# Performance work log

Hardware: AMD Instinct MI355X
Metric: run time of the kernel (lower is better)

## Reference

```python
"""Bidirectional hybrid encoder trunk: DEPTH parallel-head-group layers.

Each layer: sandwich RMSNorm around ONE mixer sub-layer in which a single combined
input projection feeds three parallel head groups (2-D neighbourhood attention,
chunked gMLP spatial gating, Conformer convolution module). Each group is
multiplied by its own SiLU gate path, the groups are concatenated and passed
through ONE output projection.

Inputs:  x (BATCH, SEQ, D_MODEL) float32 plus per-layer parameters stacked on a
         leading DEPTH axis.
Output:  (BATCH, SEQ, D_MODEL)
"""
import jax, jax.numpy as jnp
from jax import lax
import numpy as np

D_MODEL = 2048
BATCH = 4
SEQ = 2048
DEPTH = 2

GRID_W = 64
WIN_H_MAX = 8
WIN_W = 16
A_HEAD_DIM = 128
D_A = D_MODEL // 2
A_HEADS = D_A // A_HEAD_DIM
CHUNK = 128
D_B = D_MODEL // 4
B_GROUPS = 4
B_GROUP_DIM = D_B // B_GROUPS
D_C = D_MODEL // 4
CONV_W = 31
D_MIX = D_A + D_B + D_C
SPLIT_SIZES = [D_A] * 4 + [D_B] * 3 + [D_C] * 3
D_IN = sum(SPLIT_SIZES)
EPS = 1e-6


def rms_norm(x, g):
    xf = x.astype(jnp.float32)
    y = xf * lax.rsqrt(jnp.mean(xf * xf, axis=-1, keepdims=True) + EPS)
    return (y * g.astype(jnp.float32)).astype(x.dtype)


def layer_norm(x, g, b):
    xf = x.astype(jnp.float32)
    mu = jnp.mean(xf, axis=-1, keepdims=True)
    xc = xf - mu
    var = jnp.mean(xc * xc, axis=-1, keepdims=True)
    y = xc * lax.rsqrt(var + EPS) * g.astype(jnp.float32) + b.astype(jnp.float32)
    return y.astype(x.dtype)


def neighbourhood_attention(q, k, v, rpb):
    """q,k,v: (B, T, D_A); rpb: (A_HEADS, 2*WIN_H_MAX-1, 2*WIN_W-1). Returns (B, T, D_A)."""
    bsz, t, _ = q.shape
    rows = t // GRID_W
    kh = min(WIN_H_MAX, rows)

    def to_grid(z):
        return z.reshape(bsz, rows, GRID_W, A_HEADS, A_HEAD_DIM).transpose(0, 3, 1, 2, 4)

    qg = to_grid(q) * (A_HEAD_DIM ** -0.5)
    kg = to_grid(k)
    vg = to_grid(v)
    cols = np.arange(GRID_W)
    col_start = np.clip(cols - WIN_W // 2, 0, GRID_W - WIN_W)
    col_idx = col_start[:, None] + np.arange(WIN_W)[None, :]
    dc = col_idx - cols[:, None] + (WIN_W - 1)
    rpb_f = rpb.astype(jnp.float32)

    def one_row(r):
        rs = jnp.clip(r - kh // 2, 0, rows - kh)
        k_rows = lax.dynamic_slice_in_dim(kg, rs, kh, axis=2)
        v_rows = lax.dynamic_slice_in_dim(vg, rs, kh, axis=2)
        k_win = k_rows[:, :, :, col_idx, :]
        v_win = v_rows[:, :, :, col_idx, :]
        q_row = lax.dynamic_index_in_dim(qg, r, axis=2, keepdims=False)
        s = jnp.einsum('bhwd,bhiwjd->bhwij', q_row, k_win).astype(jnp.float32)
        dr = rs + jnp.arange(kh) - r + (WIN_H_MAX - 1)
        bias = rpb_f[:, dr][:, :, dc].transpose(0, 2, 1, 3)
        s = s + bias[None]
        p = jax.nn.softmax(s.reshape(bsz, A_HEADS, GRID_W, kh * WIN_W), axis=-1)
        p = p.reshape(bsz, A_HEADS, GRID_W, kh, WIN_W).astype(v.dtype)
        return jnp.einsum('bhwij,bhiwjd->bhwd', p, v_win)

    out = lax.map(one_row, jnp.arange(rows))
    return out.transpose(1, 0, 3, 2, 4).reshape(bsz, t, D_A)


def spatial_gating(u, v, ln_g, ln_b, w_s, b_s):
    """gMLP spatial gating unit over chunks of CHUNK positions. u,v: (B,T,D_B)."""
    bsz, t, _ = u.shape
    u = jax.nn.gelu(u, approximate=False)
    v = layer_norm(jax.nn.gelu(v, approximate=False), ln_g, ln_b)
    vc = v.reshape(bsz, t // CHUNK, CHUNK, B_GROUPS, B_GROUP_DIM)
    s = jnp.einsum('gts,bnsgc->bntgc', w_s, vc) + b_s.T[None, None, :, :, None]
    return u * s.reshape(bsz, t, D_B)


def conformer_conv(a, b, conv_w, conv_b, ln_g, ln_b, pw_w, pw_b):
    """GLU -> centred depthwise conv (width CONV_W) -> channel norm -> swish -> pointwise."""
    h = a * jax.nn.sigmoid(b)
    h = lax.conv_general_dilated(
        h, conv_w, window_strides=(1,), padding=[(CONV_W // 2, CONV_W // 2)],
        dimension_numbers=('NWC', 'WIO', 'NWC'), feature_group_count=D_C) + conv_b
    h = jax.nn.silu(layer_norm(h, ln_g, ln_b))
    return h @ pw_w + pw_b


def setup_inputs(seed: int = 0) -> dict:
    key = jax.random.key(seed)
    ks = jax.random.split(key, 16)
    f32 = jnp.float32
    nrm = lambda k, shape, s: jax.random.normal(k, shape, f32) * s
    return {
        'x': nrm(ks[0], (BATCH, SEQ, D_MODEL), 1.0),
        'pre_norm_g': 1.0 + nrm(ks[1], (DEPTH, D_MODEL), 0.02),
        'w_in': nrm(ks[2], (DEPTH, D_MODEL, D_IN), D_MODEL ** -0.5),
        'attn_rpb': nrm(ks[3], (DEPTH, A_HEADS, 2 * WIN_H_MAX - 1, 2 * WIN_W - 1), 0.1),
        'sgu_ln_g': 1.0 + nrm(ks[4], (DEPTH, D_B), 0.02),
        'sgu_ln_b': nrm(ks[5], (DEPTH, D_B), 0.01),
        'sgu_w': nrm(ks[6], (DEPTH, B_GROUPS, CHUNK, CHUNK), CHUNK ** -0.5),
        'sgu_b': 1.0 + nrm(ks[7], (DEPTH, B_GROUPS, CHUNK), 0.01),
        'conv_w': nrm(ks[8], (DEPTH, CONV_W, 1, D_C), CONV_W ** -0.5),
        'conv_b': nrm(ks[9], (DEPTH, D_C), 0.01),
        'conv_ln_g': 1.0 + nrm(ks[10], (DEPTH, D_C), 0.02),
        'conv_ln_b': nrm(ks[11], (DEPTH, D_C), 0.01),
        'conv_pw_w': nrm(ks[12], (DEPTH, D_C, D_C), D_C ** -0.5),
        'conv_pw_b': nrm(ks[13], (DEPTH, D_C), 0.01),
        'w_out': nrm(ks[14], (DEPTH, D_MIX, D_MODEL), D_MIX ** -0.5),
        'post_norm_g': 1.0 + nrm(ks[15], (DEPTH, D_MODEL), 0.02),
    }


def reference(x, pre_norm_g, w_in, attn_rpb, sgu_ln_g, sgu_ln_b, sgu_w, sgu_b,
              conv_w, conv_b, conv_ln_g, conv_ln_b, conv_pw_w, conv_pw_b,
              w_out, post_norm_g):
    offsets = np.cumsum(SPLIT_SIZES)[:-1].tolist()
    for l in range(DEPTH):
        h = rms_norm(x, pre_norm_g[l])
        z = h @ w_in[l]
        q, k, v, g_a, u_b, v_b, g_b, a_c, b_c, g_c = jnp.split(z, offsets, axis=-1)
        y_a = neighbourhood_attention(q, k, v, attn_rpb[l]) * jax.nn.silu(g_a)
        y_b = spatial_gating(u_b, v_b, sgu_ln_g[l], sgu_ln_b[l], sgu_w[l], sgu_b[l]) * jax.nn.silu(g_b)
        y_c = conformer_conv(a_c, b_c, conv_w[l], conv_b[l], conv_ln_g[l], conv_ln_b[l],
                             conv_pw_w[l], conv_pw_b[l]) * jax.nn.silu(g_c)
        y = jnp.concatenate([y_a, y_b, y_c], axis=-1) @ w_out[l]
        x = x + rms_norm(y, post_norm_g[l])
    return x
```

## Files before the change

kernel.hip:

```cpp
#include <hip/hip_runtime.h>
#include <hip/hip_cooperative_groups.h>
#include <cstdio>
namespace cg = cooperative_groups;

#define LAS __attribute__((address_space(3)))
typedef unsigned short bf16_t;
typedef short bf16x8 __attribute__((ext_vector_type(8)));
typedef float f32x4 __attribute__((ext_vector_type(4)));
typedef float f32x2 __attribute__((ext_vector_type(2)));
typedef unsigned u32x4 __attribute__((ext_vector_type(4)));
typedef unsigned u32x2 __attribute__((ext_vector_type(2)));

constexpr int DM = 2048, NB = 4, SEQ = 2048, MTOK = NB * SEQ, DEPTH = 2;
constexpr int DIN = 7168, DMIX = 2048;
constexpr int OFF_Q = 0, OFF_K = 1024, OFF_V = 2048, OFF_GA = 3072, OFF_UB = 4096, OFF_VB = 4608, OFF_GB = 5120, OFF_AC = 5632, OFF_BC = 6144, OFF_GC = 6656;
constexpr float EPS = 1e-6f;

constexpr size_t MiB = 1u << 20;
constexpr size_t WS_WIN = 0;
constexpr size_t WS_WOUT = 56 * MiB;
constexpr size_t WS_PW = 72 * MiB;
constexpr size_t WS_SGW = 73 * MiB;
constexpr size_t WS_SSQ = 74 * MiB;
constexpr size_t WS_CTL = 75 * MiB;
// ... 79 lines not shown
                for (int bj = 0; bj < 2; ++bj)
#pragma unroll
                    for (int n = 0; n < 2; ++n) { const f32x4 v = acc[ai][bj][m][n]; *(f32x4*)(rowp + bj * HALF + n * 16) = v; s += (v[0] * v[0] + v[1] * v[1]) + (v[2] * v[2] + v[3] * v[3]); }
                s += __shfl_xor(s, 16); s += __shfl_xor(s, 32);
                if (fq == 0) ssq[(size_t)row * 32 + u.pn * 4 + wc] = s; }
    }
};

template <class Epi, class Sched>
__device__ __forceinline__ void gemm_phase(LAS unsigned char* lds, const Gemm g, const Sched& S, const Epi& E) {
    int tid = threadIdx.x; asm volatile("" : "+v"(tid));
    const int wid = __builtin_amdgcn_readfirstlane(tid >> 6), lane = tid & 63, wr = wid >> 2, wc = wid & 3, fr = lane & 15, fq = lane >> 4;
    const int K = g.K, nt = K / BK;
    unsigned voffA[2], voffB[2];
#pragma unroll
    for (int i = 0; i < 2; ++i) { int R, C; stage_rc(tid * 16 + i * 8192, R, C); const int Rb = Epi::PERM ? ((R & ~31) + perm32(R & 31)) : R;
        voffA[i] = (unsigned)(R * K + C) * 2u; voffB[i] = (unsigned)(Rb * K + C) * 2u; }
    const size_t kstep = (size_t)(BK * 2);
    const size_t hstep = (size_t)HALF * K * 2;
    const size_t tstep = 2 * hstep;
    const unsigned ldsw = (unsigned)wid * 1024u;
    const int aoff = lds_byte(wr * 64 + fr, fq * 8), boff = lds_byte(wc * 32 + fr, fq * 8);
#define PG8_SA(b, h) (((b) * 2 + (h)) * HTB)
#define PG8_SB(b, h) ((4 + (b) * 2 + (h)) * HTB)
#define PG8_STAGE(bufoff, gbase, voff) do { _Pragma("unroll") for (int _i = 0; _i < 2; ++_i) \
        __builtin_amdgcn_global_load_lds((const unsigned*)((const char*)(gbase) + (voff)[_i]), (LAS unsigned*)(lds + (bufoff) + ldsw + _i * 8192), 16, 0, 0); } while (0)
#define PG8_LDA(dst, b, h) do { _Pragma("unroll") for (int m = 0; m < 4; ++m) _Pragma("unroll") for (int k = 0; k < 2; ++k) dst[m][k] = *(const LAS bf16x8*)(lds + PG8_SA(b, h) + aoff + m * 2048 + k * 1024); } while (0)
#define PG8_LDB(dst, b, h) do { _Pragma("unroll") for (int n = 0; n < 2; ++n) _Pragma("unroll") for (int k = 0; k < 2; ++k) dst[n][k] = *(const LAS bf16x8*)(lds + PG8_SB(b, h) + boff + n * 2048 + k * 1024); } while (0)
#define PG8_MMA(ai, bj, At, Bt) do { __builtin_amdgcn_s_setprio(1); _Pragma("unroll") for (int m = 0; m < 4; ++m) _Pragma("unroll") for (int n = 0; n < 2; ++n) _Pragma("unroll") for (int k = 0; k < 2; ++k) \
        acc[ai][bj][m][n] = __builtin_amdgcn_mfma_f32_16x16x32_bf16(Bt[n][k], At[m][k], acc[ai][bj][m][n], 0, 0, 0); __builtin_amdgcn_s_setprio(0); } while (0)
#define PG8_WAIT_V(n) asm volatile("s_waitcnt vmcnt(" #n ")" ::: "memory")
#define PG8_WAIT_L(n) asm volatile("s_waitcnt lgkmcnt(" #n ")" ::: "memory")
#define PG8_BAR __builtin_amdgcn_s_barrier()
#define PG8_SCHED __builtin_amdgcn_sched_barrier(0)
    Unit cur, nxt; int ui = 0;
    if (!S.next(0, cur)) return;
    f32x4 acc[2][2][4][2];
#pragma unroll
    for (int a = 0; a < 2; ++a)
#pragma unroll
        for (int b = 0; b < 2; ++b)
#pragma unroll
            for (int m = 0; m < 4; ++m)
#pragma unroll
                for (int n = 0; n < 2; ++n) acc[a][b][m][n] = (f32x4){0.f, 0.f, 0.f, 0.f};
    bf16x8 At[4][2], B0[2][2], B1[2][2];
    const char* cA = (const char*)g.A + (size_t)cur.pm * tstep; const char* cB = (const char*)g.Bt + (size_t)cur.pn * tstep;
    S.a_ready(cur);
    PG8_STAGE(PG8_SB(0, 0), cB, voffB); PG8_STAGE(PG8_SA(0, 0), cA, voffA); PG8_STAGE(PG8_SB(0, 1), cB + hstep, voffB); PG8_STAGE(PG8_SA(0, 1), cA + hstep, voffA);
    if (wr == 1) PG8_BAR;
    PG8_WAIT_V(4); PG8_BAR;
    PG8_STAGE(PG8_SB(1, 0), cB + kstep, voffB); PG8_STAGE(PG8_SA(1, 0), cA + kstep, voffA); PG8_STAGE(PG8_SB(1, 1), cB + hstep + kstep, voffB);
    PG8_WAIT_V(6); PG8_BAR;
    for (;;) {
        const bool has_next = S.next(ui + 1, nxt);
        const char* nA = has_next ? (const char*)g.A + (size_t)nxt.pm * tstep : cA; const char* nB = has_next ? (const char*)g.Bt + (size_t)nxt.pn * tstep : cB;
        for (int t = 0; t < nt; t += 2) {
            const bool last = (t == nt - 2);
            const char* a1 = cA + (size_t)(t + 1) * kstep;
            const char* a2 = last ? nA : cA + (size_t)(t + 2) * kstep; const char* b2 = last ? nB : cB + (size_t)(t + 2) * kstep;
            const char* a3 = a2 + kstep; const char* b3 = b2 + kstep;
            if (last && has_next) S.a_ready(nxt);
            PG8_LDB(B0, 0, 0); PG8_SCHED; PG8_LDA(At, 0, 0); PG8_STAGE(PG8_SA(1, 1), a1 + hstep, voffA);
            PG8_WAIT_L(8); PG8_BAR; PG8_WAIT_L(0); PG8_MMA(0, 0, At, B0); PG8_BAR; PG8_SCHED;
            PG8_LDB(B1, 0, 1); PG8_STAGE(PG8_SB(0, 0), b2, voffB);
            PG8_BAR; PG8_WAIT_L(0); PG8_MMA(0, 1, At, B1); PG8_BAR;
            PG8_LDA(At, 0, 1); PG8_STAGE(PG8_SA(0, 0), a2, voffA);
            PG8_BAR; PG8_WAIT_L(0); PG8_MMA(1, 0, At, B0); PG8_BAR; PG8_SCHED;
            PG8_STAGE(PG8_SB(0, 1), b2 + hstep, voffB);
            PG8_WAIT_V(6); PG8_BAR; PG8_MMA(1, 1, At, B1); PG8_BAR;
            PG8_LDB(B0, 1, 0); PG8_SCHED; PG8_LDA(At, 1, 0); PG8_STAGE(PG8_SA(0, 1), a2 + hstep, voffA);
            PG8_WAIT_L(8); PG8_BAR; PG8_WAIT_L(0); PG8_MMA(0, 0, At, B0); PG8_BAR; PG8_SCHED;
            PG8_LDB(B1, 1, 1); PG8_STAGE(PG8_SB(1, 0), b3, voffB);
            PG8_BAR; PG8_WAIT_L(0); PG8_MMA(0, 1, At, B1); PG8_BAR;
            PG8_LDA(At, 1, 1); PG8_STAGE(PG8_SA(1, 0), a3, voffA);
            PG8_BAR; PG8_WAIT_L(0); PG8_MMA(1, 0, At, B0); PG8_BAR; PG8_SCHED;
            PG8_STAGE(PG8_SB(1, 1), b3 + hstep, voffB);
            PG8_WAIT_V(6); PG8_BAR; PG8_MMA(1, 1, At, B1); PG8_BAR;
        }
        E(acc, cur, wr, wc, fr, fq); S.done(cur);
        if (!has_next) break;
#pragma unroll
        for (int a = 0; a < 2; ++a)
#pragma unroll
            for (int b = 0; b < 2; ++b)
#pragma unroll
                for (int m = 0; m < 4; ++m)
#pragma unroll
                    for (int n = 0; n < 2; ++n) acc[a][b][m][n] = (f32x4){0.f, 0.f, 0.f, 0.f};
        cur = nxt; cA = nA; cB = nB; ++ui;
    }
    PG8_WAIT_V(0);
    if (wr == 0) PG8_BAR;
    PG8_BAR;
#undef PG8_SA
#undef PG8_SB
#undef PG8_STAGE
#undef PG8_LDA
#undef PG8_LDB
#undef PG8_MMA
#undef PG8_WAIT_V
#undef PG8_WAIT_L
#undef PG8_BAR
#undef PG8_SCHED
}
}

__device__ __forceinline__ void p0_transpose_item(const float* W, int K, int N, bf16_t* WT, LAS float* scr, int item, int lane) {
    const int nblk = N / 32, kb = item / nblk, nb = item % nblk, k0 = 64 * kb, n0 = 32 * nb;
    float tv[32];
#pragma unroll
    for (int i = 0; i < 32; ++i) { const int kk = 2 * i + (lane >> 5); tv[i] = W[(size_t)(k0 + kk) * N + n0 + (lane & 31)]; }
#pragma unroll
    for (int i = 0; i < 32; ++i) { const int kk = 2 * i + (lane >> 5); scr[kk * 33 + (lane & 31)] = tv[i]; }
    LDS_WAIT(); asm volatile("" ::: "memory");
    const int c = lane & 7;
#pragma unroll
    for (int j = 0; j < 4; ++j) { const int n = (lane >> 3) + 8 * j; const LAS float* s = scr + (8 * c) * 33 + n;
        u32x4 o; o.x = cvt_pk_bf16(s[0 * 33], s[1 * 33]); o.y = cvt_pk_bf16(s[2 * 33], s[3 * 33]); o.z = cvt_pk_bf16(s[4 * 33], s[5 * 33]); o.w = cvt_pk_bf16(s[6 * 33], s[7 * 33]);
        *(u32x4*)(WT + (size_t)(n0 + n) * K + k0 + 8 * c) = o; }
    LDS_WAIT(); asm volatile("" ::: "memory");
}

template <bool HAS_Y, bool WRITE_X, bool WRITE_H>
__device__ __forceinline__ void row_update(const float* xrow, const float* yrow, const float* ssq_row, const float* gpost, const float* gpre, float* xout, bf16_t* hout, int lane) {
    f32x4 v[8];
    const f32x4* xr = (const f32x4*)xrow + lane;
#pragma unroll
    for (int j = 0; j < 8; ++j) v[j] = xr[64 * j];
    if (HAS_Y) {
        float s = ssq_row[lane & 31];
#pragma unroll
        for (int o = 1; o < 32; o <<= 1) s += __shfl_xor(s, o);
        const float rstd = 1.0f / sqrtf(s * (1.0f / DM) + EPS);
        const f32x4* yr = (const f32x4*)yrow + lane; const f32x4* gp = (const f32x4*)gpost + lane;
#pragma unroll
        for (int j = 0; j < 8; ++j) { const f32x4 y = yr[64 * j], g = gp[64 * j]; v[j] = v[j] + (y * rstd) * g; }
    }
    if (WRITE_X) { f32x4* xo = (f32x4*)xout + lane;
#pragma unroll
        for (int j = 0; j < 8; ++j) xo[64 * j] = v[j]; }
    if (WRITE_H) {
        float s2 = 0.f;
#pragma unroll
        for (int j = 0; j < 8; ++j) s2 += (v[j][0] * v[j][0] + v[j][1] * v[j][1]) + (v[j][2] * v[j][2] + v[j][3] * v[j][3]);
        const float rstd2 = 1.0f / sqrtf(wave_sum(s2) * (1.0f / DM) + EPS);
        const f32x4* gq = (const f32x4*)gpre + lane; u32x2* ho = (u32x2*)hout + lane;
#pragma unroll
        for (int j = 0; j < 8; ++j) { const f32x4 g = gq[64 * j]; u32x2 w; w.x = cvt_pk_bf16(v[j][0] * rstd2 * g[0], v[j][1] * rstd2 * g[1]); w.y = cvt_pk_bf16(v[j][2] * rstd2 * g[2], v[j][3] * rstd2 * g[3]); ho[64 * j] = w; }
    }
}

#define SCHED_BAR() __builtin_amdgcn_sched_barrier(0)
__device__ __forceinline__ void attn_wave_item(const bf16_t* Z, const bf16_t* VT, const LAS float* rpbl, bf16_t* YC, int b, int h, int r, int j, int lane) {
    const int fr = lane & 15, fq = lane >> 4;
    const int rs = min(max(r - 4, 0), 24);
    const int kc0 = (j == 0) ? 0 : (j == 1) ? 8 : (j == 2) ? 24 : 32;
    const int w = j * 16 + fr;
    const int tokq = b * SEQ + r * 64 + w;
    const int cs = min(max(w - 8, 0), 48);
    bf16x8 qf[4];
    { const bf16_t* qp = Z + (size_t)tokq * DIN + OFF_Q + h * 128 + 8 * fq;
#pragma unroll
      for (int s = 0; s < 4; ++s) qf[s] = *(const bf16x8*)(qp + 32 * s); }
    const int kcl = 8 * (fr >> 2) + (fr & 3);
    const bf16_t* kbase = Z + (size_t)(b * SEQ + rs * 64 + kc0 + kcl) * DIN + OFF_K + h * 128 + 8 * fq;
    bf16x8 kb[2][16];
#define ATT_LOADK(buf, bt) do { _Pragma("unroll") for (int ii = 0; ii < 2; ++ii) _Pragma("unroll") for (int hf = 0; hf < 2; ++hf) _Pragma("unroll") for (int s = 0; s < 4; ++s) \
        kb[buf][(ii * 2 + hf) * 4 + s] = *(const bf16x8*)(kbase + (size_t)((2 * (bt) + ii) * 64 + 4 * hf) * DIN + 32 * s); } while (0)
    f32x4 sacc[8][2];
    ATT_LOADK(0, 0);
#pragma unroll
    for (int bt = 0; bt < 4; ++bt) {
        if (bt < 3) ATT_LOADK((bt + 1) & 1, bt + 1);
        SCHED_BAR();
#pragma unroll
        for (int ii = 0; ii < 2; ++ii)
#pragma unroll
            for (int hf = 0; hf < 2; ++hf) {
                f32x4 a = (f32x4){0.f, 0.f, 0.f, 0.f};
#pragma unroll
                for (int s = 0; s < 4; ++s) a = __builtin_amdgcn_mfma_f32_16x16x32_bf16(kb[bt & 1][(ii * 2 + hf) * 4 + s], qf[s], a, 0, 0, 0);
                sacc[2 * bt + ii][hf] = a;
            }
        SCHED_BAR();
    }
#undef ATT_LOADK
    const bf16_t* vbase = VT + (size_t)(h * 128 + fr) * MTOK + b * SEQ + rs * 64 + kc0 + 8 * fq;
    bf16x8 vb[2][16];
#define ATT_LOADV(buf, bt) do { _Pragma("unroll") for (int ii = 0; ii < 2; ++ii) _Pragma("unroll") for (int dt = 0; dt < 8; ++dt) \
        vb[buf][ii * 8 + dt] = *(const bf16x8*)(vbase + (size_t)(16 * dt) * MTOK + (2 * (bt) + ii) * 64); } while (0)
    ATT_LOADV(0, 0);
    SCHED_BAR();
    const float scale = 0.08838834764831845f;
    const LAS float* rp = rpbl + h * (15 * 31);
    float mx = -1e30f;
#pragma unroll
    for (int i = 0; i < 8; ++i) {
        const int dr = rs + i - r + 7;
#pragma unroll
        for (int hf = 0; hf < 2; ++hf)
#pragma unroll
            for (int rg = 0; rg < 4; ++rg) {
                const int kc = kc0 + 8 * fq + 4 * hf + rg;
                const bool valid = (kc >= cs) && (kc < cs + 16);
                const int dc = min(max(kc - w + 15, 0), 30);
                const float sv = sacc[i][hf][rg] * scale + rp[dr * 31 + dc];
                sacc[i][hf][rg] = valid ? sv : -1e30f;
                mx = fmaxf(mx, sacc[i][hf][rg]);
            }
    }
    mx = fmaxf(mx, __shfl_xor(mx, 16)); mx = fmaxf(mx, __shfl_xor(mx, 32));
    float sum = 0.f;
    bf16x8 pf[8];
#pragma unroll
    for (int i = 0; i < 8; ++i) {
        float pv[8];
#pragma unroll
        for (int hf = 0; hf < 2; ++hf)
#pragma unroll
            for (int rg = 0; rg < 4; ++rg) { const float sv = sacc[i][hf][rg]; const float pe = (sv > -1e29f) ? __expf(sv - mx) : 0.f; pv[hf * 4 + rg] = pe; sum += pe; }
        u32x4 pk; pk.x = cvt_pk_bf16(pv[0], pv[1]); pk.y = cvt_pk_bf16(pv[2], pv[3]); pk.z = cvt_pk_bf16(pv[4], pv[5]); pk.w = cvt_pk_bf16(pv[6], pv[7]);
        pf[i] = __builtin_bit_cast(bf16x8, pk);
    }
    sum += __shfl_xor(sum, 16); sum += __shfl_xor(sum, 32);
    const float inv = __builtin_amdgcn_rcpf(sum);
    f32x4 oacc[8];
#pragma unroll
    for (int dt = 0; dt < 8; ++dt) oacc[dt] = (f32x4){0.f, 0.f, 0.f, 0.f};
    const bf16_t* gp = Z + (size_t)tokq * DIN + OFF_GA + h * 128 + 4 * fq;
    u32x2 gwv[8];
#pragma unroll
    for (int bt = 0; bt < 4; ++bt) {
        if (bt < 3) ATT_LOADV((bt + 1) & 1, bt + 1);
        else {
#pragma unroll
            for (int dt = 0; dt < 8; ++dt) gwv[dt] = *(const u32x2*)(gp + 16 * dt);
        }
        SCHED_BAR();
#pragma unroll
        for (int ii = 0; ii < 2; ++ii)
#pragma unroll
            for (int dt = 0; dt < 8; ++dt) oacc[dt] = __builtin_amdgcn_mfma_f32_16x16x32_bf16(vb[bt & 1][ii * 8 + dt], pf[2 * bt + ii], oacc[dt], 0, 0, 0);
        SCHED_BAR();
    }
#undef ATT_LOADV
    bf16_t* op = YC + (size_t)tokq * DMIX + h * 128 + 4 * fq;
#pragma unroll
    for (int dt = 0; dt < 8; ++dt) {
        const u32x2 gw = gwv[dt];
        const float g0 = silu_f(bf_lo(gw.x)), g1 = silu_f(bf_hi(gw.x)), g2 = silu_f(bf_lo(gw.y)), g3 = silu_f(bf_hi(gw.y));
        u32x2 o; o.x = cvt_pk_bf16(oacc[dt][0] * inv * g0, oacc[dt][1] * inv * g1); o.y = cvt_pk_bf16(oacc[dt][2] * inv * g2, oacc[dt][3] * inv * g3);
        *(u32x2*)(op + 16 * dt) = o;
    }
}

constexpr int SGU_ROWB = 272;
__device__ __forceinline__ void sgu_item(LAS unsigned char* lds, const bf16_t* Z, const bf16_t* SGW, const float* ln_g, const float* ln_b, const float* b_s, bf16_t* YC, int item, int wid, int lane) {
    const int g = item & 3, bn = item >> 2;
    const int tk0 = bn * 128;
    const int fr = lane & 15, fq = lane >> 4;
    float lg[8], lb[8];
    { const f32x4* gp4 = (const f32x4*)(ln_g + 8 * lane); const f32x4* bp4 = (const f32x4*)(ln_b + 8 * lane); const f32x4 a0 = gp4[0], a1 = gp4[1], c0 = bp4[0], c1 = bp4[1];
      lg[0] = a0[0]; lg[1] = a0[1]; lg[2] = a0[2]; lg[3] = a0[3]; lg[4] = a1[0]; lg[5] = a1[1]; lg[6] = a1[2]; lg[7] = a1[3];
      lb[0] = c0[0]; lb[1] = c0[1]; lb[2] = c0[2]; lb[3] = c0[3]; lb[4] = c1[0]; lb[5] = c1[1]; lb[6] = c1[2]; lb[7] = c1[3]; }
#pragma unroll 1
    for (int hb = 0; hb < 2; ++hb) {
        u32x4 raw[8];
#pragma unroll
        for (int q = 0; q < 8; ++q) raw[q] = *(const u32x4*)(Z + (size_t)(tk0 + 16 * wid + 8 * hb + q) * DIN + OFF_VB + 8 * lane);
        SCHED_BAR();
        float x[8][8], sm[8];
#pragma unroll
        for (int q = 0; q < 8; ++q) {
            x[q][0] = bf_lo(raw[q].x); x[q][1] = bf_hi(raw[q].x); x[q][2] = bf_lo(raw[q].y); x[q][3] = bf_hi(raw[q].y); x[q][4] = bf_lo(raw[q].z); x[q][5] = bf_hi(raw[q].z); x[q][6] = bf_lo(raw[q].w); x[q][7] = bf_hi(raw[q].w);
            float a = 0.f;
#pragma unroll
            for (int e = 0; e < 8; ++e) { x[q][e] = gelu_f(x[q][e]); a += x[q][e]; }
            sm[q] = a;
        }
#pragma unroll
        for (int o = 1; o < 64; o <<= 1)
#pragma unroll
            for (int q = 0; q < 8; ++q) sm[q] += __shfl_xor(sm[q], o);
        float sq[8];
#pragma unroll
        for (int q = 0; q < 8; ++q) { const float mean = sm[q] * (1.0f / 512.0f); float a = 0.f;
#pragma unroll
            for (int e = 0; e < 8; ++e) { x[q][e] -= mean; a += x[q][e] * x[q][e]; }
            sq[q] = a; }
#pragma unroll
        for (int o = 1; o < 64; o <<= 1)
#pragma unroll
            for (int q = 0; q < 8; ++q) sq[q] += __shfl_xor(sq[q], o);
        if ((lane >> 4) == g) {
            const int cl = 8 * (lane & 15);
#pragma unroll
            for (int q = 0; q < 8; ++q) { const float rstd = 1.0f / sqrtf(sq[q] * (1.0f / 512.0f) + EPS); const int s = 16 * wid + 8 * hb + q;
#pragma unroll
                for (int e = 0; e < 8; ++e) { const float y = x[q][e] * rstd * lg[e] + lb[e]; *(LAS bf16_t*)(lds + (cl + e) * SGU_ROWB + s * 2) = (bf16_t)(cvt_pk_bf16(y, 0.f) & 0xffffu); } }
        }
    }
    const int t = 16 * wid + fr, tok = tk0 + t;
    const bf16_t* zr = Z + (size_t)tok * DIN + g * 128 + 4 * fq;
    u32x2 uwv[8], gwv[8];
#pragma unroll
    for (int ct = 0; ct < 8; ++ct) { uwv[ct] = *(const u32x2*)(zr + OFF_UB + 16 * ct); gwv[ct] = *(const u32x2*)(zr + OFF_GB + 16 * ct); }
    const float bs = b_s[g * 128 + t];
    bf16x8 wf[4];
    { const bf16_t* wp = SGW + (size_t)(g * 128 + 16 * wid + fr) * 128 + 8 * fq;
#pragma unroll
      for (int ks = 0; ks < 4; ++ks) wf[ks] = *(const bf16x8*)(wp + 32 * ks); }
    __syncthreads();
    f32x4 acc[8];
#pragma unroll
    for (int ct = 0; ct < 8; ++ct) {
        f32x4 a = (f32x4){0.f, 0.f, 0.f, 0.f};
#pragma unroll
        for (int ks = 0; ks < 4; ++ks) { const bf16x8 vf = *(const LAS bf16x8*)(lds + (16 * ct + fr) * SGU_ROWB + (32 * ks + 8 * fq) * 2); a = __builtin_amdgcn_mfma_f32_16x16x32_bf16(vf, wf[ks], a, 0, 0, 0); }
        acc[ct] = a;
    }
    bf16_t* op = YC + (size_t)tok * DMIX + 1024 + g * 128 + 4 * fq;
#pragma unroll
    for (int ct = 0; ct < 8; ++ct) {
        const u32x2 uw = uwv[ct], gw = gwv[ct];
        const float u0 = gelu_f(bf_lo(uw.x)), u1 = gelu_f(bf_hi(uw.x)), u2 = gelu_f(bf_lo(uw.y)), u3 = gelu_f(bf_hi(uw.y));
        const float g0 = silu_f(bf_lo(gw.x)), g1 = silu_f(bf_hi(gw.x)), g2 = silu_f(bf_lo(gw.y)), g3 = silu_f(bf_hi(gw.y));
        u32x2 o; o.x = cvt_pk_bf16(u0 * (acc[ct][0] + bs) * g0, u1 * (acc[ct][1] + bs) * g1); o.y = cvt_pk_bf16(u2 * (acc[ct][2] + bs) * g2, u3 * (acc[ct][3] + bs) * g3);
        *(u32x2*)(op + 16 * ct) = o;
    }
    __syncthreads();
}

constexpr int CV_G_OFF = 0, CV_G_ROWS = 62, CV_C_OFF = 63488, CV_A_ROWB = 1040;
__device__ __forceinline__ unsigned glu_pk(unsigned a, unsigned b) { return cvt_pk_bf16(bf_lo(a) * sigmoid_f(bf_lo(b)), bf_hi(a) * sigmoid_f(bf_hi(b))); }
__device__ __forceinline__ void conv_item(LAS unsigned char* lds, const bf16_t* Z, const bf16_t* PWT, const float* cw, const float* cb, const float* ln_g, const float* ln_b, const float* pwb, bf16_t* YC, int item, int tid, int wid, int lane) {
    const int b = item >> 6, t0 = (item & 63) * 32;
#define REOPAQUE() do { asm volatile("" : "+v"(tid)); lane = tid & 63; fr = lane & 15; fq = lane >> 4; } while (0)
    int fr, fq;
    REOPAQUE();
#pragma unroll 1
    for (int ps = 0; ps < 2; ++ps) {
        u32x4 av[4], bv[4]; bool ok[4];
#pragma unroll
        for (int q = 0; q < 4; ++q) {
            const int wk = tid + 512 * (4 * ps + q), tt = wk >> 6, c8 = (wk & 63) * 8, pp = t0 - 15 + tt;
            ok[q] = (tt < CV_G_ROWS) && (pp >= 0) && (pp < SEQ);
            av[q] = (u32x4){0u, 0u, 0u, 0u}; bv[q] = (u32x4){0u, 0u, 0u, 0u};
            if (ok[q]) { const bf16_t* zr = Z + (size_t)(b * SEQ + pp) * DIN + c8; av[q] = *(const u32x4*)(zr + OFF_AC); bv[q] = *(const u32x4*)(zr + OFF_BC); }
        }
        SCHED_BAR();
#pragma unroll
        for (int q = 0; q < 4; ++q) {
            const int wk = tid + 512 * (4 * ps + q), tt = wk >> 6, c8 = (wk & 63) * 8;
            u32x4 o; o.x = glu_pk(av[q].x, bv[q].x); o.y = glu_pk(av[q].y, bv[q].y); o.z = glu_pk(av[q].z, bv[q].z); o.w = glu_pk(av[q].w, bv[q].w);
            if (tt < CV_G_ROWS) *(LAS u32x4*)(lds + CV_G_OFF + tt * 1024 + c8 * 2) = o;
        }
    }
    __syncthreads();
    REOPAQUE();
    {
        const int cp = tid & 255, th = tid >> 8;
        float w0[31], w1[31];
#pragma unroll
        for (int jj = 0; jj < 31; ++jj) { const f32x2 wv = *(const f32x2*)(cw + jj * 512 + 2 * cp); w0[jj] = wv[0]; w1[jj] = wv[1]; }
        const f32x2 bias = *(const f32x2*)(cb + 2 * cp);
        float a0[16], a1[16];
#pragma unroll
        for (int o = 0; o < 16; ++o) { a0[o] = bias[0]; a1[o] = bias[1]; }
#pragma unroll
        for (int tl = 0; tl < 46; ++tl) {
            const unsigned gv = *(const LAS unsigned*)(lds + CV_G_OFF + (16 * th + tl) * 1024 + cp * 4);
            const float h0 = bf_lo(gv), h1 = bf_hi(gv);
#pragma unroll
            for (int o = 0; o < 16; ++o) { const int jj = tl - o; if (jj >= 0 && jj <= 30) { a0[o] += h0 * w0[jj]; a1[o] += h1 * w1[jj]; } }
        }
#pragma unroll
        for (int o = 0; o < 16; ++o) *(LAS f32x2*)(lds + CV_C_OFF + (16 * th + o) * 2048 + cp * 8) = (f32x2){a0[o], a1[o]};
    }
    __syncthreads();
    REOPAQUE();
    const bf16_t* pw = PWT + (size_t)(64 * wid + fr) * 512 + 8 * fq;
    bf16x8 pfb[2][4];
#pragma unroll
    for (int nt = 0; nt < 4; ++nt) pfb[0][nt] = *(const bf16x8*)(pw + (size_t)(16 * nt) * 512);
    {
        const f32x4 g0 = *(const f32x4*)(ln_g + 8 * lane), g1 = *(const f32x4*)(ln_g + 8 * lane + 4), b0 = *(const f32x4*)(ln_b + 8 * lane), b1 = *(const f32x4*)(ln_b + 8 * lane + 4);
        f32x4 x0[4], x1[4]; float sm[4], sq[4];
#pragma unroll
        for (int q = 0; q < 4; ++q) { const int t = 4 * wid + q;
            x0[q] = *(const LAS f32x4*)(lds + CV_C_OFF + t * 2048 + lane * 32); x1[q] = *(const LAS f32x4*)(lds + CV_C_OFF + t * 2048 + lane * 32 + 16);
            sm[q] = (x0[q][0] + x0[q][1]) + (x0[q][2] + x0[q][3]) + (x1[q][0] + x1[q][1]) + (x1[q][2] + x1[q][3]); }
#pragma unroll
        for (int o = 1; o < 64; o <<= 1)
#pragma unroll
            for (int q = 0; q < 4; ++q) sm[q] += __shfl_xor(sm[q], o);
#pragma unroll
        for (int q = 0; q < 4; ++q) { const float mean = sm[q] * (1.0f / 512.0f); x0[q] = x0[q] - mean; x1[q] = x1[q] - mean;
            sq[q] = (x0[q][0] * x0[q][0] + x0[q][1] * x0[q][1]) + (x0[q][2] * x0[q][2] + x0[q][3] * x0[q][3]) + (x1[q][0] * x1[q][0] + x1[q][1] * x1[q][1]) + (x1[q][2] * x1[q][2] + x1[q][3] * x1[q][3]); }
#pragma unroll
        for (int o = 1; o < 64; o <<= 1)
#pragma unroll
            for (int q = 0; q < 4; ++q) sq[q] += __shfl_xor(sq[q], o);
#pragma unroll
        for (int q = 0; q < 4; ++q) { const int t = 4 * wid + q;
            const float rstd = 1.0f / sqrtf(sq[q] * (1.0f / 512.0f) + EPS);
            const f32x4 y0 = x0[q] * rstd * g0 + b0, y1 = x1[q] * rstd * g1 + b1;
            u32x4 o; o.x = cvt_pk_bf16(silu_f(y0[0]), silu_f(y0[1])); o.y = cvt_pk_bf16(silu_f(y0[2]), silu_f(y0[3])); o.z = cvt_pk_bf16(silu_f(y1[0]), silu_f(y1[1])); o.w = cvt_pk_bf16(silu_f(y1[2]), silu_f(y1[3]));
            *(LAS u32x4*)(lds + t * CV_A_ROWB + lane * 16) = o; }
    }
    __syncthreads();
    {
        f32x4 acc[4][2];
#pragma unroll
        for (int nt = 0; nt < 4; ++nt) { acc[nt][0] = (f32x4){0.f, 0.f, 0.f, 0.f}; acc[nt][1] = (f32x4){0.f, 0.f, 0.f, 0.f}; }
#pragma unroll
        for (int ks = 0; ks < 16; ++ks) {
            if (ks < 15) {
#pragma unroll
                for (int nt = 0; nt < 4; ++nt) pfb[(ks + 1) & 1][nt] = *(const bf16x8*)(pw + (size_t)(16 * nt) * 512 + 32 * (ks + 1));
            }
            SCHED_BAR();
            bf16x8 af[2];
#pragma unroll
            for (int tt = 0; tt < 2; ++tt) af[tt] = *(const LAS bf16x8*)(lds + (16 * tt + fr) * CV_A_ROWB + (32 * ks + 8 * fq) * 2);
#pragma unroll
            for (int nt = 0; nt < 4; ++nt) {
                acc[nt][0] = __builtin_amdgcn_mfma_f32_16x16x32_bf16(pfb[ks & 1][nt], af[0], acc[nt][0], 0, 0, 0);
                acc[nt][1] = __builtin_amdgcn_mfma_f32_16x16x32_bf16(pfb[ks & 1][nt], af[1], acc[nt][1], 0, 0, 0); }
            SCHED_BAR();
        }
        REOPAQUE();
        u32x2 gwv[2][4]; f32x4 pbv[4];
#pragma unroll
        for (int nt = 0; nt < 4; ++nt) { const int n4 = 64 * wid + 16 * nt + 4 * fq; pbv[nt] = *(const f32x4*)(pwb + n4);
#pragma unroll
            for (int tt = 0; tt < 2; ++tt) gwv[tt][nt] = *(const u32x2*)(Z + (size_t)(b * SEQ + t0 + 16 * tt + fr) * DIN + OFF_GC + n4); }
        SCHED_BAR();
#pragma unroll
        for (int tt = 0; tt < 2; ++tt) {
            const int tok = b * SEQ + t0 + 16 * tt + fr;
#pragma unroll
            for (int nt = 0; nt < 4; ++nt) {
                const int n4 = 64 * wid + 16 * nt + 4 * fq;
                const f32x4 pb = pbv[nt]; const u32x2 gw = gwv[tt][nt];
                const float g0 = silu_f(bf_lo(gw.x)), g1 = silu_f(bf_hi(gw.x)), g2 = silu_f(bf_lo(gw.y)), g3 = silu_f(bf_hi(gw.y));
                u32x2 o; o.x = cvt_pk_bf16((acc[nt][tt][0] + pb[0]) * g0, (acc[nt][tt][1] + pb[1]) * g1); o.y = cvt_pk_bf16((acc[nt][tt][2] + pb[2]) * g2, (acc[nt][tt][3] + pb[3]) * g3);
                *(u32x2*)(YC + (size_t)tok * DMIX + 1536 + n4) = o;
            }
        }
    }
    __syncthreads();
#undef REOPAQUE
}

#define XB_TMO      128
#define XB_XCNT(j)  (256  + 64 * (j))
#define XB_XSUB(j)  (1280 + 64 * (j))
#define XB_XGEN(j)  (2304 + 64 * (j))
#define XB_TOP      3328
#define XB_TOPGEN   3392
#define XCD_BAR_WORDS 3456
#define XB_SPIN_CAP (1u << 18)

__device__ __forceinline__ unsigned xb_ld(unsigned* p)              { return __hip_atomic_load(p, __ATOMIC_RELAXED, __HIP_MEMORY_SCOPE_AGENT); }
__device__ __forceinline__ unsigned xb_add(unsigned* p, unsigned v) { return __hip_atomic_fetch_add(p, v, __ATOMIC_RELAXED, __HIP_MEMORY_SCOPE_AGENT); }
__device__ __forceinline__ unsigned xb_xcc_id() { return (unsigned)__builtin_amdgcn_s_getreg((3 << 11) | 20) & 0xFu; }
#define XB_SPIN(cond, bar) do { unsigned _sp = 0; while (cond) { __builtin_amdgcn_s_sleep(1); \
    if ((++_sp & 255u) == 0u) { if (xb_ld(&(bar)[XB_TMO])) break; if (_sp > XB_SPIN_CAP) { atomicAdd(&(bar)[XB_TMO], 1u); break; } } } } while (0)

struct XcdBarrier {
    unsigned* bar; unsigned x;
    volatile LAS unsigned* st;
};

__device__ __forceinline__ XcdBarrier xcd_barrier_post(unsigned* bar, volatile LAS unsigned* st) {
    XcdBarrier b; b.bar = bar; b.x = xb_xcc_id(); b.st = st;
    if (threadIdx.x == 0) (void)xb_add(&bar[XB_XCNT(b.x)], 1u);
    return b;
}
__device__ __forceinline__ void xcd_barrier_complete(unsigned* bar, unsigned x, unsigned& nloc, unsigned& nx) {
    const unsigned G = gridDim.x * gridDim.y * gridDim.z;
    unsigned sum, cnt, mine, sp = 0u;
    for (;;) {
        sum = 0u; cnt = 0u; mine = 0u;
#pragma unroll
        for (unsigned j = 0; j < 16; ++j) { const unsigned c = xb_ld(&bar[XB_XCNT(j)]); sum += c; cnt += (c > 0u) ? 1u : 0u; mine = (j == x) ? c : mine; }
        if (sum == G) break;
        __builtin_amdgcn_s_sleep(1);
        if ((++sp & 255u) == 0u) { if (xb_ld(&bar[XB_TMO])) break; if (sp > XB_SPIN_CAP) { atomicAdd(&bar[XB_TMO], 1u); break; } }
    }
    nloc = mine > 0u ? mine : 1u; nx = cnt > 0u ? cnt : 1u;
}

__device__ __forceinline__ void xcd_barrier(const XcdBarrier& b) {
    asm volatile("s_waitcnt vmcnt(0)" ::: "memory");
    __syncthreads();
    if (threadIdx.x == 0) {
        unsigned* bar = b.bar;
        __builtin_amdgcn_s_waitcnt(0);
        unsigned nloc = b.st[0], nx = b.st[1];
        if (nloc == 0u) { xcd_barrier_complete(bar, b.x, nloc, nx); b.st[0] = nloc; b.st[1] = nx; }
        const unsigned old = xb_add(&bar[XB_XSUB(b.x)], 1u);
        const unsigned gen = old / nloc;
        if (old + 1u == (gen + 1u) * nloc) {
            __builtin_amdgcn_fence(__ATOMIC_RELEASE, "agent");
            asm volatile("s_waitcnt vmcnt(0)" ::: "memory");
            const unsigned og = xb_add(&bar[XB_TOP], 1u);
            const unsigned tg = og / nx;
            if (og + 1u == (tg + 1u) * nx) xb_add(&bar[XB_TOPGEN], 1u);
            else XB_SPIN(xb_ld(&bar[XB_TOPGEN]) == tg, bar);
            __builtin_amdgcn_fence(__ATOMIC_ACQUIRE, "agent");
            xb_add(&bar[XB_XGEN(b.x)], 1u);
            asm volatile("s_waitcnt vmcnt(0)" ::: "memory");
        } else {
            XB_SPIN(xb_ld(&bar[XB_XGEN(b.x)]) == gen, bar);
            __builtin_amdgcn_fence(__ATOMIC_ACQUIRE, "agent");
            asm volatile("s_waitcnt vmcnt(0)" ::: "memory");
        }
    }
    __syncthreads();
}

struct Params { const float* in[16]; float* out; unsigned char* ws; unsigned long long use_cg; };

__global__ void __launch_bounds__(512, 2) fwd_megakernel(Params p) {
    extern __shared__ __attribute__((aligned(16))) unsigned char lds_raw[];
    cg::grid_group grid = cg::this_grid();
    LAS unsigned char* lds = (LAS unsigned char*)lds_raw;
    const int G = gridDim.x, bx = blockIdx.x, NGW = G * 8;
    { volatile LAS unsigned* misc = (volatile LAS unsigned*)(lds + 131072); if (threadIdx.x < 64) misc[threadIdx.x] = 0u; }
    __syncthreads();
    XcdBarrier bar = xcd_barrier_post((unsigned*)(p.ws + WS_CTL), (volatile LAS unsigned*)(lds + 131072));
#define GRID_BAR() do { if (p.use_cg) grid.sync(); else xcd_barrier(bar); } while (0)
#define FRESH_IDS() int tid = threadIdx.x; asm volatile("" : "+v"(tid)); const int lane = tid & 63, wid = __builtin_amdgcn_readfirstlane(tid >> 6); const int gw = bx * 8 + wid; (void)gw; (void)lane
    unsigned char* ws = p.ws;
    const float* x = p.in[0]; const float* pre_g = p.in[1]; const float* w_in = p.in[2]; const float* rpb = p.in[3];
    const float* sgu_ln_g = p.in[4]; const float* sgu_ln_b = p.in[5]; const float* sgu_w = p.in[6]; const float* sgu_b = p.in[7];
    const float* conv_w = p.in[8]; const float* conv_b = p.in[9]; const float* conv_ln_g = p.in[10]; const float* conv_ln_b = p.in[11];
    const float* conv_pw_w = p.in[12]; const float* conv_pw_b = p.in[13]; const float* w_out = p.in[14]; const float* post_g = p.in[15];
    bf16_t* WinT = (bf16_t*)(ws + WS_WIN); bf16_t* WoutT = (bf16_t*)(ws + WS_WOUT); bf16_t* PwT = (bf16_t*)(ws + WS_PW); bf16_t* SgW = (bf16_t*)(ws + WS_SGW);
    float* SSQ = (float*)(ws + WS_SSQ); bf16_t* H = (bf16_t*)(ws + WS_H); bf16_t* Z = (bf16_t*)(ws + WS_Z); bf16_t* VT = (bf16_t*)(ws + WS_VT);
    bf16_t* YC = (bf16_t*)(ws + WS_YC); float* Y = (float*)(ws + WS_Y); float* X1 = (float*)(ws + WS_X1);

    {
        FRESH_IDS();
        LAS float* scr = (LAS float*)(lds + wid * 16384);
        constexpr int I_IN = (DM / 64) * (DIN / 32), I_PW = (512 / 64) * (512 / 32);
        constexpr int NITEMS = I_IN + 2 * I_PW;
        for (int it = gw; it < NITEMS; it += NGW) {
            int r = it;
            if (r < I_IN) { p0_transpose_item(w_in, DM, DIN, WinT, scr, r, lane); continue; } r -= I_IN;
            { const int l = r / I_PW; p0_transpose_item(conv_pw_w + (size_t)l * 512 * 512, 512, 512, PwT + (size_t)l * 512 * 512, scr, r % I_PW, lane); }
        }
        for (int i = gw * 64 + lane; i < 2 * 4 * 128 * 128 / 2; i += NGW * 64) { const f32x2 v = *(const f32x2*)(sgu_w + 2 * (size_t)i); ((unsigned*)SgW)[i] = cvt_pk_bf16(v[0], v[1]); }
        for (int m = gw; m < MTOK; m += NGW) row_update<false, false, true>(x + (size_t)m * DM, nullptr, nullptr, nullptr, pre_g, nullptr, H + (size_t)m * DM, lane);
    }
    GRID_BAR();

#pragma unroll 1
    for (int l = 0; l < DEPTH; ++l) {
        const float* xin = (l == 0) ? x : X1;
        float* xout = (l == DEPTH - 1) ? p.out : X1;
        {
            const bf16_t* W = WinT + (size_t)l * DIN * DM;
            { pg8::Gemm g{H, W, MTOK, DIN - 1024, DM}; pg8::StaticOrder S; S.init(MTOK, DIN - 1024, G, bx, 8, 4); pg8::EpiBf16 E{Z, DIN};
              pg8::gemm_phase<pg8::EpiBf16, pg8::StaticOrder>(lds, g, S, E); }
            const int cvt_first = (G > 128) ? 128 : 0;
            if (l == 0 && bx >= cvt_first) {
                FRESH_IDS();
                LAS float* scr = (LAS float*)(lds + wid * 16384);
                constexpr int I_IN = (DM / 64) * (DIN / 32), I_OUT = (DMIX / 64) * (DM / 32);
                const int gw2 = (bx - cvt_first) * 8 + wid, NGW2 = (G - cvt_first) * 8;
                for (int it = gw2; it < I_IN + 2 * I_OUT; it += NGW2) {
                    int r = it;
                    if (r < I_OUT) { p0_transpose_item(w_out, DMIX, DM, WoutT, scr, r, lane); continue; } r -= I_OUT;
                    if (r < I_IN) { p0_transpose_item(w_in + (size_t)DM * DIN, DM, DIN, WinT + (size_t)DIN * DM, scr, r, lane); continue; } r -= I_IN;
                    p0_transpose_item(w_out + (size_t)DMIX * DM, DMIX, DM, WoutT + (size_t)DM * DMIX, scr, r, lane);
                }
            }
            { pg8::Gemm g{W + (size_t)OFF_V * DM, H, 1024, MTOK, DM}; pg8::StaticOrder S; S.init(1024, MTOK, G, bx, 1 << 30, 0); pg8::EpiBf16 E{VT, MTOK};
              pg8::gemm_phase<pg8::EpiBf16, pg8::StaticOrder>(lds, g, S, E); }
        }
        GRID_BAR();
        {
            { FRESH_IDS();
            for (int it = bx; it < 256; it += G)
                conv_item(lds, Z, PwT + (size_t)l * 512 * 512, conv_w + (size_t)l * 31 * 512, conv_b + l * 512, conv_ln_g + l * 512, conv_ln_b + l * 512, conv_pw_b + l * 512, YC, it, tid, wid, lane); }
            { FRESH_IDS();
            for (int it = bx; it < 256; it += G)
                sgu_item(lds, Z, SgW + (size_t)l * 4 * 128 * 128, sgu_ln_g + l * 512, sgu_ln_b + l * 512, sgu_b + l * 512, YC, it, wid, lane); }
            { FRESH_IDS();
            LAS float* rpbl = (LAS float*)lds;
            { float rv[8];
#pragma unroll
              for (int k = 0; k < 8; ++k) { const int i = tid + 512 * k; rv[k] = (i < 8 * 15 * 31) ? rpb[(size_t)l * 8 * 15 * 31 + i] : 0.f; }
#pragma unroll
              for (int k = 0; k < 8; ++k) { const int i = tid + 512 * k; if (i < 8 * 15 * 31) rpbl[i] = rv[k]; } }
            __syncthreads();
            for (int wi = gw; wi < NB * 8 * 32 * 4; wi += NGW) {
                const int j = wi & 3, r = (wi >> 2) & 31, h = (wi >> 7) & 7, b = wi >> 10;
                attn_wave_item(Z, VT, rpbl, YC, b, h, r, j, lane);
            } }
        }
        GRID_BAR();
        {
            pg8::Gemm g{YC, WoutT + (size_t)l * DM * DMIX, MTOK, DM, DMIX}; pg8::StaticOrder S; S.init(MTOK, DM, G, bx, 1 << 30, 0); pg8::EpiF32Ssq E{Y, DM, SSQ};
            pg8::gemm_phase<pg8::EpiF32Ssq, pg8::StaticOrder>(lds, g, S, E);
        }
        GRID_BAR();
        if (l == 0) {
            FRESH_IDS();
            for (int m = gw; m < MTOK; m += NGW)
                row_update<true, true, true>(xin + (size_t)m * DM, Y + (size_t)m * DM, SSQ + (size_t)m * 32, post_g + l * DM, pre_g + (l + 1) * DM, xout + (size_t)m * DM, H + (size_t)m * DM, lane);
            GRID_BAR();
        } else {
            FRESH_IDS();
            for (int m = gw; m < MTOK; m += NGW)
                row_update<true, true, false>(xin + (size_t)m * DM, Y + (size_t)m * DM, SSQ + (size_t)m * 32, post_g + l * DM, nullptr, xout + (size_t)m * DM, nullptr, lane);
        }
    }
}

extern "C" void kernel_launch(void* const* d_in, const int* in_sizes, int n_in, void* d_out, int out_size, void* d_ws, size_t ws_size, hipStream_t stream) {
    static int grid_blocks = 0;
    if (grid_blocks == 0) {
        if (n_in != 16 || ws_size < WS_END) { fprintf(stderr, "kernel_launch: unexpected n_in %d / ws_size %zu\n", n_in, ws_size); grid_blocks = -1; return; }
        int dev = 0, cus = 0, per_cu = 0;
        hipGetDevice(&dev);
        hipDeviceGetAttribute(&cus, hipDeviceAttributeMultiprocessorCount, dev);
        if (hipFuncSetAttribute((const void*)fwd_megakernel, hipFuncAttributeMaxDynamicSharedMemorySize, LDS_BYTES) != hipSuccess) fprintf(stderr, "kernel_launch: hipFuncSetAttribute failed\n");
        if (hipOccupancyMaxActiveBlocksPerMultiprocessor(&per_cu, (const void*)fwd_megakernel, 512, LDS_BYTES) != hipSuccess || per_cu < 1) { fprintf(stderr, "kernel_launch: occupancy query says %d\n", per_cu); per_cu = 1; }
        (void)hipGetLastError();
        grid_blocks = cus * 1;
    }
    if (grid_blocks < 0) return;
    if (hipMemsetAsync((char*)d_ws + WS_CTL, 0, CTL_BYTES, stream) != hipSuccess) { fprintf(stderr, "kernel_launch: memset failed\n"); return; }
    Params p{};
    for (int i = 0; i < 16; ++i) p.in[i] = (const float*)d_in[i];
    p.out = (float*)d_out; p.ws = (unsigned char*)d_ws;
    void* args[] = {&p};
    hipError_t e = hipLaunchCooperativeKernel((const void*)fwd_megakernel, dim3(grid_blocks), dim3(512), args, LDS_BYTES, stream);
    if (e != hipSuccess) fprintf(stderr, "cooperative launch failed: %s (grid %d)\n", hipGetErrorString(e), grid_blocks);
}
```

Before: 996.4 us.

## Stage attention K/V windows in shared LDS per block; deepen conv weight prefetch

Neighbourhood attention changes from independent per-wave items to block-level items. The 8 waves of a block cover 8 consecutive query rows and share one K window and one V window, which are staged cooperatively into swizzled LDS. MFMA operands are then read from LDS instead of each wave issuing its own global loads, removing redundant K/V traffic across overlapping row windows. The cost is extra __syncthreads, 15 staging registers per thread, and a remapped grid-to-item order. Separately, the conv pointwise weight prefetch is deepened from double to quad buffering, which raises register pressure.

```diff
diff --git a/kernel.hip b/kernel.hip
--- a/kernel.hip
+++ b/kernel.hip
@@ -255,46 +255,58 @@
 }
 
 #define SCHED_BAR() __builtin_amdgcn_sched_barrier(0)
-__device__ __forceinline__ void attn_wave_item(const bf16_t* Z, const bf16_t* VT, const LAS float* rpbl, bf16_t* YC, int b, int h, int r, int j, int lane) {
+__device__ __forceinline__ int swz16(int rr, int pc4) { const int ob = rr * 64 + pc4 * 16; return ob ^ (((ob >> 9) & 1) << 5); }
+__device__ __forceinline__ void attn_block_item(LAS unsigned char* lds, const LAS float* rpbl, const bf16_t* Z, const bf16_t* VT, bf16_t* YC, int b, int h, int rb, int j, int tid, int wid, int lane) {
+    asm volatile("" : "+v"(tid)); lane = tid & 63;
     const int fr = lane & 15, fq = lane >> 4;
-    const int rs = min(max(r - 4, 0), 24);
+    const int r0 = 8 * rb;
+    const int ub0 = min(max(r0 - 4, 0), 24), nb = min(max(r0 + 3, 0), 24) + 8 - ub0;
     const int kc0 = (j == 0) ? 0 : (j == 1) ? 8 : (j == 2) ? 24 : 32;
+    const int r = r0 + wid, rs = min(max(r - 4, 0), 24), sl0 = rs - ub0;
     const int w = j * 16 + fr;
     const int tokq = b * SEQ + r * 64 + w;
     const int cs = min(max(w - 8, 0), 48);
+    u32x4 stg[15];
+    {
+        const int key = tid >> 4, pc = tid & 15;
+        const bf16_t* kp = Z + (size_t)(b * SEQ + ub0 * 64 + kc0 + key) * DIN + OFF_K + h * 128 + 8 * pc;
+#pragma unroll
+        for (int sl = 0; sl < 15; ++sl) if (sl < nb) stg[sl] = *(const u32x4*)(kp + (size_t)sl * 64 * DIN);
+    }
     bf16x8 qf[4];
     { const bf16_t* qp = Z + (size_t)tokq * DIN + OFF_Q + h * 128 + 8 * fq;
 #pragma unroll
       for (int s = 0; s < 4; ++s) qf[s] = *(const bf16x8*)(qp + 32 * s); }
-    const int kcl = 8 * (fr >> 2) + (fr & 3);
-    const bf16_t* kbase = Z + (size_t)(b * SEQ + rs * 64 + kc0 + kcl) * DIN + OFF_K + h * 128 + 8 * fq;
-    bf16x8 kb[2][16];
-#define ATT_LOADK(buf, bt) do { _Pragma("unroll") for (int ii = 0; ii < 2; ++ii) _Pragma("unroll") for (int hf = 0; hf < 2; ++hf) _Pragma("unroll") for (int s = 0; s < 4; ++s) \
-        kb[buf][(ii * 2 + hf) * 4 + s] = *(const bf16x8*)(kbase + (size_t)((2 * (bt) + ii) * 64 + 4 * hf) * DIN + 32 * s); } while (0)
+    SCHED_BAR();
+    {
+        const int key = tid >> 4, pc = tid & 15;
+        const int woff = ((key >> 4) * 4 + (pc >> 2)) * 1024 + swz16(key & 15, pc & 3);
+#pragma unroll
+        for (int sl = 0; sl < 15; ++sl) if (sl < nb) *(LAS u32x4*)(lds + sl * 8192 + woff) = stg[sl];
+    }
+    __syncthreads();
+    {
+        const int d = tid >> 2, c = tid & 3;
+        const bf16_t* vp = VT + (size_t)(h * 128 + d) * MTOK + b * SEQ + ub0 * 64 + kc0 + 8 * c;
+#pragma unroll
+        for (int sl = 0; sl < 15; ++sl) if (sl < nb) stg[sl] = *(const u32x4*)(vp + sl * 64);
+    }
+    const bf16_t* gp = Z + (size_t)tokq * DIN + OFF_GA + h * 128 + 4 * fq;
+    u32x2 gwv[8];
+#pragma unroll
+    for (int dt = 0; dt < 8; ++dt) gwv[dt] = *(const u32x2*)(gp + 16 * dt);
+    SCHED_BAR();
     f32x4 sacc[8][2];
-    ATT_LOADK(0, 0);
-#pragma unroll
-    for (int bt = 0; bt < 4; ++bt) {
-        if (bt < 3) ATT_LOADK((bt + 1) & 1, bt + 1);
-        SCHED_BAR();
-#pragma unroll
-        for (int ii = 0; ii < 2; ++ii)
-#pragma unroll
-            for (int hf = 0; hf < 2; ++hf) {
-                f32x4 a = (f32x4){0.f, 0.f, 0.f, 0.f};
-#pragma unroll
-                for (int s = 0; s < 4; ++s) a = __builtin_amdgcn_mfma_f32_16x16x32_bf16(kb[bt & 1][(ii * 2 + hf) * 4 + s], qf[s], a, 0, 0, 0);
-                sacc[2 * bt + ii][hf] = a;
-            }
-        SCHED_BAR();
-    }
-#undef ATT_LOADK
-    const bf16_t* vbase = VT + (size_t)(h * 128 + fr) * MTOK + b * SEQ + rs * 64 + kc0 + 8 * fq;
-    bf16x8 vb[2][16];
-#define ATT_LOADV(buf, bt) do { _Pragma("unroll") for (int ii = 0; ii < 2; ++ii) _Pragma("unroll") for (int dt = 0; dt < 8; ++dt) \
-        vb[buf][ii * 8 + dt] = *(const bf16x8*)(vbase + (size_t)(16 * dt) * MTOK + (2 * (bt) + ii) * 64); } while (0)
-    ATT_LOADV(0, 0);
-    SCHED_BAR();
+    const int rdo = swz16(fr, fq);
+#pragma unroll
+    for (int i = 0; i < 8; ++i)
+#pragma unroll
+        for (int hf = 0; hf < 2; ++hf) {
+            f32x4 a = (f32x4){0.f, 0.f, 0.f, 0.f};
+#pragma unroll
+            for (int s = 0; s < 4; ++s) a = __builtin_amdgcn_mfma_f32_16x16x32_bf16(*(const LAS bf16x8*)(lds + (sl0 + i) * 8192 + (hf * 4 + s) * 1024 + rdo), qf[s], a, 0, 0, 0);
+            sacc[i][hf] = a;
+        }
     const float scale = 0.08838834764831845f;
     const LAS float* rp = rpbl + h * (15 * 31);
     float mx = -1e30f;
@@ -305,7 +317,7 @@
         for (int hf = 0; hf < 2; ++hf)
 #pragma unroll
             for (int rg = 0; rg < 4; ++rg) {
-                const int kc = kc0 + 8 * fq + 4 * hf + rg;
+                const int kc = kc0 + 16 * hf + 4 * fq + rg;
                 const bool valid = (kc >= cs) && (kc < cs + 16);
                 const int dc = min(max(kc - w + 15, 0), 30);
                 const float sv = sacc[i][hf][rg] * scale + rp[dr * 31 + dc];
@@ -328,26 +340,21 @@
     }
     sum += __shfl_xor(sum, 16); sum += __shfl_xor(sum, 32);
     const float inv = __builtin_amdgcn_rcpf(sum);
+    __syncthreads();
+    {
+        const int d = tid >> 2, c = tid & 3;
+        const int wo0 = (d >> 4) * 1024 + swz16(d & 15, 2 * (c & 1)) + 8 * (c >> 1), wo1 = (d >> 4) * 1024 + swz16(d & 15, 2 * (c & 1) + 1) + 8 * (c >> 1);
+#pragma unroll
+        for (int sl = 0; sl < 15; ++sl) if (sl < nb) { *(LAS u32x2*)(lds + sl * 8192 + wo0) = (u32x2){stg[sl].x, stg[sl].y}; *(LAS u32x2*)(lds + sl * 8192 + wo1) = (u32x2){stg[sl].z, stg[sl].w}; }
+    }
+    __syncthreads();
     f32x4 oacc[8];
 #pragma unroll
     for (int dt = 0; dt < 8; ++dt) oacc[dt] = (f32x4){0.f, 0.f, 0.f, 0.f};
-    const bf16_t* gp = Z + (size_t)tokq * DIN + OFF_GA + h * 128 + 4 * fq;
-    u32x2 gwv[8];
-#pragma unroll
-    for (int bt = 0; bt < 4; ++bt) {
-        if (bt < 3) ATT_LOADV((bt + 1) & 1, bt + 1);
-        else {
-#pragma unroll
-            for (int dt = 0; dt < 8; ++dt) gwv[dt] = *(const u32x2*)(gp + 16 * dt);
-        }
-        SCHED_BAR();
-#pragma unroll
-        for (int ii = 0; ii < 2; ++ii)
-#pragma unroll
-            for (int dt = 0; dt < 8; ++dt) oacc[dt] = __builtin_amdgcn_mfma_f32_16x16x32_bf16(vb[bt & 1][ii * 8 + dt], pf[2 * bt + ii], oacc[dt], 0, 0, 0);
-        SCHED_BAR();
-    }
-#undef ATT_LOADV
+#pragma unroll
+    for (int i = 0; i < 8; ++i)
+#pragma unroll
+        for (int dt = 0; dt < 8; ++dt) oacc[dt] = __builtin_amdgcn_mfma_f32_16x16x32_bf16(*(const LAS bf16x8*)(lds + (sl0 + i) * 8192 + dt * 1024 + rdo), pf[i], oacc[dt], 0, 0, 0);
     bf16_t* op = YC + (size_t)tokq * DMIX + h * 128 + 4 * fq;
 #pragma unroll
     for (int dt = 0; dt < 8; ++dt) {
@@ -356,6 +363,7 @@
         u32x2 o; o.x = cvt_pk_bf16(oacc[dt][0] * inv * g0, oacc[dt][1] * inv * g1); o.y = cvt_pk_bf16(oacc[dt][2] * inv * g2, oacc[dt][3] * inv * g3);
         *(u32x2*)(op + 16 * dt) = o;
     }
+    __syncthreads();
 }
 
 constexpr int SGU_ROWB = 272;
@@ -484,9 +492,11 @@
     __syncthreads();
     REOPAQUE();
     const bf16_t* pw = PWT + (size_t)(64 * wid + fr) * 512 + 8 * fq;
-    bf16x8 pfb[2][4];
-#pragma unroll
-    for (int nt = 0; nt < 4; ++nt) pfb[0][nt] = *(const bf16x8*)(pw + (size_t)(16 * nt) * 512);
+    bf16x8 pfb[4][4];
+#pragma unroll
+    for (int k0 = 0; k0 < 3; ++k0)
+#pragma unroll
+        for (int nt = 0; nt < 4; ++nt) pfb[k0][nt] = *(const bf16x8*)(pw + (size_t)(16 * nt) * 512 + 32 * k0);
     {
         const f32x4 g0 = *(const f32x4*)(ln_g + 8 * lane), g1 = *(const f32x4*)(ln_g + 8 * lane + 4), b0 = *(const f32x4*)(ln_b + 8 * lane), b1 = *(const f32x4*)(ln_b + 8 * lane + 4);
         f32x4 x0[4], x1[4]; float sm[4], sq[4];
@@ -519,9 +529,9 @@
         for (int nt = 0; nt < 4; ++nt) { acc[nt][0] = (f32x4){0.f, 0.f, 0.f, 0.f}; acc[nt][1] = (f32x4){0.f, 0.f, 0.f, 0.f}; }
 #pragma unroll
         for (int ks = 0; ks < 16; ++ks) {
-            if (ks < 15) {
-#pragma unroll
-                for (int nt = 0; nt < 4; ++nt) pfb[(ks + 1) & 1][nt] = *(const bf16x8*)(pw + (size_t)(16 * nt) * 512 + 32 * (ks + 1));
+            if (ks < 13) {
+#pragma unroll
+                for (int nt = 0; nt < 4; ++nt) pfb[(ks + 3) & 3][nt] = *(const bf16x8*)(pw + (size_t)(16 * nt) * 512 + 32 * (ks + 3));
             }
             SCHED_BAR();
             bf16x8 af[2];
@@ -529,8 +539,8 @@
             for (int tt = 0; tt < 2; ++tt) af[tt] = *(const LAS bf16x8*)(lds + (16 * tt + fr) * CV_A_ROWB + (32 * ks + 8 * fq) * 2);
 #pragma unroll
             for (int nt = 0; nt < 4; ++nt) {
-                acc[nt][0] = __builtin_amdgcn_mfma_f32_16x16x32_bf16(pfb[ks & 1][nt], af[0], acc[nt][0], 0, 0, 0);
-                acc[nt][1] = __builtin_amdgcn_mfma_f32_16x16x32_bf16(pfb[ks & 1][nt], af[1], acc[nt][1], 0, 0, 0); }
+                acc[nt][0] = __builtin_amdgcn_mfma_f32_16x16x32_bf16(pfb[ks & 3][nt], af[0], acc[nt][0], 0, 0, 0);
+                acc[nt][1] = __builtin_amdgcn_mfma_f32_16x16x32_bf16(pfb[ks & 3][nt], af[1], acc[nt][1], 0, 0, 0); }
             SCHED_BAR();
         }
         REOPAQUE();
@@ -694,17 +704,19 @@
             for (int it = bx; it < 256; it += G)
                 sgu_item(lds, Z, SgW + (size_t)l * 4 * 128 * 128, sgu_ln_g + l * 512, sgu_ln_b + l * 512, sgu_b + l * 512, YC, it, wid, lane); }
             { FRESH_IDS();
-            LAS float* rpbl = (LAS float*)lds;
+            LAS float* rpbl = (LAS float*)(lds + 132096);
             { float rv[8];
 #pragma unroll
               for (int k = 0; k < 8; ++k) { const int i = tid + 512 * k; rv[k] = (i < 8 * 15 * 31) ? rpb[(size_t)l * 8 * 15 * 31 + i] : 0.f; }
 #pragma unroll
               for (int k = 0; k < 8; ++k) { const int i = tid + 512 * k; if (i < 8 * 15 * 31) rpbl[i] = rv[k]; } }
             __syncthreads();
-            for (int wi = gw; wi < NB * 8 * 32 * 4; wi += NGW) {
-                const int j = wi & 3, r = (wi >> 2) & 31, h = (wi >> 7) & 7, b = wi >> 10;
-                attn_wave_item(Z, VT, rpbl, YC, b, h, r, j, lane);
-            } }
+            const int vb0 = (G == 256) ? ((bx & 7) * 32 + (bx >> 3)) : bx;
+            for (int vb = vb0; vb < 256; vb += G)
+#pragma unroll 1
+                for (int k = 0; k < 2; ++k) { const int id = 2 * vb + k, pair = id >> 4;
+                    attn_block_item(lds, rpbl, Z, VT, YC, pair >> 3, pair & 7, (id >> 2) & 3, id & 3, tid, wid, lane); }
+            }
         }
         GRID_BAR();
         {
```

New measurement: 914.2 us. -8.2%, faster.
